# Optimization experiments

Measured on AMD Instinct MI355X. Metric: run time of the kernel, lower is better.

## Reference

```python
"""Hybrid decoder layer: conditioned macaron SwiGLU FFNs around a parallel-branch token mixer.

One layer (DEPTH layers in general), all mixers causal:
  h = x + 0.5 * gate1(c) * SwiGLU_1(adaLN_1(RMSNorm(x), c))
  u = adaLN_2(RMSNorm(h), c)
  [q_sb,k_sb,v_sb | q_dn,k_dn,v_dn,z_dn,b_dn,a_dn | r_sb,r_dn] = u @ W_in   (one combined projection)
  y_sb = Up_sb(StickBreakingAttention(QKNorm(q_sb), QKNorm(k_sb), v_sb))   (8 heads x 64)
  y_dn = Up_dn(GatedDeltaNet(conv+silu(q,k,v), beta, decay, out-gate z))     (4 heads x 128)
  h = h + gate2(c) * W_out(sigmoid(r_sb) * y_sb + sigmoid(r_dn) * y_dn)
  out = h + 0.5 * gate3(c) * SwiGLU_2(adaLN_3(RMSNorm(h), c))
Inputs: x (BATCH, SEQ, D_MODEL), c (BATCH, D_MODEL), per-layer weights stacked on a leading DEPTH axis.
Output: (BATCH, SEQ, D_MODEL).
"""
import jax, jax.numpy as jnp
from jax import lax
import numpy as np

D_MODEL = 1024
BATCH = 8
SEQ = 2048
DEPTH = 1

SB_HEADS = 8
SB_HEAD_DIM = 64
SB_BLOCK = 128
DN_HEADS = 4
DN_KEY_DIM = 128
DN_VALUE_DIM = 128
DN_CONV = 4
DN_CHUNK = 64
D_FF = 2816
N_MOD = 9
EPS = 1e-6

SB_W = SB_HEADS * SB_HEAD_DIM
DN_QK_W = DN_HEADS * DN_KEY_DIM
DN_V_W = DN_HEADS * DN_VALUE_DIM
IN_SPLITS = (SB_W, SB_W, SB_W, DN_QK_W, DN_QK_W, DN_V_W, DN_V_W, DN_HEADS, DN_HEADS, D_MODEL, D_MODEL)
IN_WIDTH = 3 * SB_W + 2 * DN_QK_W + 2 * DN_V_W + 2 * DN_HEADS + 2 * D_MODEL


def rms_norm(x, gain):
    xf = x.astype(jnp.float32)
    y = xf * lax.rsqrt(jnp.mean(xf * xf, axis=-1, keepdims=True) + EPS)
    return (y * gain.astype(jnp.float32)).astype(x.dtype)


def l2_norm(x):
    xf = x.astype(jnp.float32)
    return xf * lax.rsqrt(jnp.sum(xf * xf, axis=-1, keepdims=True) + EPS)


def modulate(x, shift, scale):
    return x * (1.0 + scale) + shift


def swiglu(u, w_in, w_out):
    a, b = jnp.split(u @ w_in, 2, axis=-1)
    return (jax.nn.silu(a) * b) @ w_out


def causal_depthwise_conv(x, w):
    k = w.shape[0]
    return lax.conv_general_dilated(
        x, w[:, None, :].astype(x.dtype), window_strides=(1,), padding=[(k - 1, 0)],
        dimension_numbers=("NWC", "WIO", "NWC"), feature_group_count=x.shape[-1])


def stick_breaking_attention(q, k, v):
    seq = q.shape[2]
    scale = SB_HEAD_DIM ** -0.5
    outs = []
    for blk in range(seq // SB_BLOCK):
        start = blk * SB_BLOCK
        end = start + SB_BLOCK
        qb = q[:, :, start:end]
        kb = k[:, :, :end]
        vb = v[:, :, :end]
        z = jnp.einsum("bhqd,bhkd->bhqk", qb, kb, preferred_element_type=jnp.float32) * scale
        t_pos = start + jnp.arange(SB_BLOCK)[:, None]
        s_pos = jnp.arange(end)[None, :]
        causal = s_pos < t_pos
        log_beta = jax.nn.log_sigmoid(z)
        log_keep = jnp.where(causal, jax.nn.log_sigmoid(-z), 0.0)
        later = lax.cumsum(log_keep, axis=3, reverse=True) - log_keep
        w = jnp.where(causal, jnp.exp(log_beta + later), 0.0)
        outs.append(jnp.einsum("bhqk,bhkd->bhqd", w.astype(v.dtype), vb))
    return jnp.concatenate(outs, axis=2)


def gated_delta_rule_chunked(q, k, v, g, beta):
    bsz, seq, nh, dk = q.shape
    dv = v.shape[-1]
    c = DN_CHUNK
    n = seq // c
    f32 = jnp.float32
    q = q.astype(f32) * (dk ** -0.5)
    chunk = lambda a: a.astype(f32).transpose(0, 2, 1, 3).reshape(bsz, nh, n, c, a.shape[-1])
    q, k, v = chunk(q), chunk(k), chunk(v)
    g = jnp.cumsum(g.astype(f32).transpose(0, 2, 1).reshape(bsz, nh, n, c), axis=-1)
    beta = beta.astype(f32).transpose(0, 2, 1).reshape(bsz, nh, n, c)
    kb = k * beta[..., None]
    vb = v * beta[..., None]
    incl = jnp.tril(jnp.ones((c, c), dtype=bool))
    strict = jnp.tril(jnp.ones((c, c), dtype=bool), -1)
    diff = g[..., :, None] - g[..., None, :]
    decay = jnp.where(incl, jnp.exp(jnp.where(incl, diff, 0.0)), 0.0)
    lower = jnp.where(strict, jnp.einsum("bhnid,bhnjd->bhnij", kb, k) * decay, 0.0)
    rhs = jnp.concatenate([vb, kb * jnp.exp(g)[..., None]], axis=-1)
    sol = lax.linalg.triangular_solve(lower, rhs, left_side=True, lower=True, unit_diagonal=True)
    u, w = sol[..., :dv], sol[..., dv:]
    a_qk = jnp.where(incl, jnp.einsum("bhnid,bhnjd->bhnij", q, k) * decay, 0.0)

    def step(state, inp):
        q_c, k_c, u_c, w_c, g_c, a_c = inp
        v_new = u_c - jnp.matmul(w_c, state)
        o = jnp.matmul(q_c * jnp.exp(g_c)[..., None], state) + jnp.matmul(a_c, v_new)
        g_last = g_c[..., -1]
        k_dec = k_c * jnp.exp(g_last[..., None] - g_c)[..., None]
        state = state * jnp.exp(g_last)[..., None, None] + jnp.einsum("bhcd,bhce->bhde", k_dec, v_new)
        return state, o

    xs = tuple(jnp.moveaxis(a, 2, 0) for a in (q, k, u, w, g, a_qk))
    state0 = jnp.zeros((bsz, nh, dk, dv), f32)
    _, o = lax.scan(step, state0, xs)
    o = jnp.moveaxis(o, 0, 2).reshape(bsz, nh, seq, dv)
    return o.transpose(0, 2, 1, 3)


def hybrid_mixer(u, w_in, g_q_sb, g_k_sb, w_conv, a_log, dt_bias, g_dn_out, w_up_sb, w_up_dn, w_out):
    bsz, seq, _ = u.shape
    offsets = [int(o) for o in np.cumsum(IN_SPLITS)[:-1]]
    (q_sb, k_sb, v_sb, q_dn, k_dn, v_dn, z_dn, b_dn, a_dn, r_sb, r_dn) = jnp.split(u @ w_in, offsets, axis=-1)

    to_heads = lambda t: t.reshape(bsz, seq, SB_HEADS, SB_HEAD_DIM)
    q_a = rms_norm(to_heads(q_sb), g_q_sb).transpose(0, 2, 1, 3)
    k_a = rms_norm(to_heads(k_sb), g_k_sb).transpose(0, 2, 1, 3)
    v_a = to_heads(v_sb).transpose(0, 2, 1, 3)
    y_sb = stick_breaking_attention(q_a, k_a, v_a)
    y_sb = y_sb.transpose(0, 2, 1, 3).reshape(bsz, seq, SB_W) @ w_up_sb

    qkv = jax.nn.silu(causal_depthwise_conv(jnp.concatenate([q_dn, k_dn, v_dn], axis=-1), w_conv))
    q_b, k_b, v_b = jnp.split(qkv, [DN_QK_W, 2 * DN_QK_W], axis=-1)
    q_b = l2_norm(q_b.reshape(bsz, seq, DN_HEADS, DN_KEY_DIM))
    k_b = l2_norm(k_b.reshape(bsz, seq, DN_HEADS, DN_KEY_DIM))
    v_b = v_b.reshape(bsz, seq, DN_HEADS, DN_VALUE_DIM)
    beta = jax.nn.sigmoid(b_dn.astype(jnp.float32))
    g = -jnp.exp(a_log.astype(jnp.float32)) * jax.nn.softplus(a_dn.astype(jnp.float32) + dt_bias.astype(jnp.float32))
    o = gated_delta_rule_chunked(q_b, k_b, v_b, g, beta)
    o = rms_norm(o, g_dn_out) * jax.nn.silu(z_dn.reshape(bsz, seq, DN_HEADS, DN_VALUE_DIM).astype(jnp.float32))
    y_dn = o.reshape(bsz, seq, DN_V_W).astype(u.dtype) @ w_up_dn

    merged = jax.nn.sigmoid(r_sb) * y_sb + jax.nn.sigmoid(r_dn) * y_dn
    return merged @ w_out


def setup_inputs(seed: int = 0) -> dict:
    key = jax.random.key(seed)
    ks = jax.random.split(key, 24)
    nrm = lambda k, shape, fan_in: jax.random.normal(k, shape, jnp.float32) * (fan_in ** -0.5)
    gain = lambda k, shape: 1.0 + 0.02 * jax.random.normal(k, shape, jnp.float32)
    dt = jnp.exp(jax.random.uniform(ks[14], (DEPTH, DN_HEADS), jnp.float32, np.log(1e-3), np.log(1e-1)))
    return {
        "x": jax.random.normal(ks[0], (BATCH, SEQ, D_MODEL), jnp.float32),
        "c": jax.random.normal(ks[1], (BATCH, D_MODEL), jnp.float32),
        "w_ada": nrm(ks[2], (DEPTH, D_MODEL, N_MOD * D_MODEL), D_MODEL),
        "b_ada": 0.02 * jax.random.normal(ks[3], (DEPTH, N_MOD * D_MODEL), jnp.float32),
        "g_ffn1": gain(ks[4], (DEPTH, D_MODEL)),
        "w_ffn1_in": nrm(ks[5], (DEPTH, D_MODEL, 2 * D_FF), D_MODEL),
        "w_ffn1_out": nrm(ks[6], (DEPTH, D_FF, D_MODEL), D_FF),
        "g_mix": gain(ks[7], (DEPTH, D_MODEL)),
        "w_in": nrm(ks[8], (DEPTH, D_MODEL, IN_WIDTH), D_MODEL),
        "g_q_sb": gain(ks[9], (DEPTH, SB_HEAD_DIM)),
        "g_k_sb": gain(ks[10], (DEPTH, SB_HEAD_DIM)),
        "w_conv": nrm(ks[11], (DEPTH, DN_CONV, 2 * DN_QK_W + DN_V_W), DN_CONV),
        "a_log": jnp.log(jax.random.uniform(ks[12], (DEPTH, DN_HEADS), jnp.float32, 1.0, 16.0)),
        "dt_bias": dt + jnp.log(-jnp.expm1(-dt)),
        "g_dn_out": gain(ks[13], (DEPTH, DN_VALUE_DIM)),
        "w_up_sb": nrm(ks[15], (DEPTH, SB_W, D_MODEL), SB_W),
        "w_up_dn": nrm(ks[16], (DEPTH, DN_V_W, D_MODEL), DN_V_W),
        "w_out": nrm(ks[17], (DEPTH, D_MODEL, D_MODEL), D_MODEL),
        "g_ffn2": gain(ks[18], (DEPTH, D_MODEL)),
        "w_ffn2_in": nrm(ks[19], (DEPTH, D_MODEL, 2 * D_FF), D_MODEL),
        "w_ffn2_out": nrm(ks[20], (DEPTH, D_FF, D_MODEL), D_FF),
    }


def reference(x, c, w_ada, b_ada, g_ffn1, w_ffn1_in, w_ffn1_out, g_mix, w_in, g_q_sb, g_k_sb, w_conv,
              a_log, dt_bias, g_dn_out, w_up_sb, w_up_dn, w_out, g_ffn2, w_ffn2_in, w_ffn2_out):
    h = x
    cond = jax.nn.silu(c)
    for l in range(DEPTH):
        mod = cond @ w_ada[l] + b_ada[l]
        sh1, sc1, gt1, sh2, sc2, gt2, sh3, sc3, gt3 = [m[:, None, :] for m in jnp.split(mod, N_MOD, axis=-1)]
        u = modulate(rms_norm(h, g_ffn1[l]), sh1, sc1)
        h = h + 0.5 * gt1 * swiglu(u, w_ffn1_in[l], w_ffn1_out[l])
        u = modulate(rms_norm(h, g_mix[l]), sh2, sc2)
        h = h + gt2 * hybrid_mixer(u, w_in[l], g_q_sb[l], g_k_sb[l], w_conv[l], a_log[l], dt_bias[l],
                                   g_dn_out[l], w_up_sb[l], w_up_dn[l], w_out[l])
        u = modulate(rms_norm(h, g_ffn2[l]), sh3, sc3)
        h = h + 0.5 * gt3 * swiglu(u, w_ffn2_in[l], w_ffn2_out[l])
    return h.astype(x.dtype)
```

## Files before the change

### kernel.hip

```cpp
#include <hip/hip_runtime.h>
#include <hip/hip_cooperative_groups.h>
#include <cstdio>
namespace cg = cooperative_groups;

#define LAS __attribute__((address_space(3)))
typedef unsigned short bf16_t;
typedef short bf16x8 __attribute__((ext_vector_type(8)));
typedef float f32x4 __attribute__((ext_vector_type(4)));
typedef unsigned u32x4 __attribute__((ext_vector_type(4)));
typedef unsigned u32x2 __attribute__((ext_vector_type(2)));
typedef float f32x16 __attribute__((ext_vector_type(16)));
typedef float f32x2 __attribute__((ext_vector_type(2)));
typedef __bf16 nbf16x2 __attribute__((ext_vector_type(2)));

constexpr int T = 16384, D = 1024, SEQ = 2048, NB = 8, FF = 2816, NIN = 5632, INW = 5640, NMOD = 9216;
constexpr int C_QSB = 0, C_KSB = 512, C_VSB = 1024, C_QDN = 1536, C_KDN = 2048, C_VDN = 2560, C_ZDN = 3072, C_RSB = 3584, C_RDN = 4608;
constexpr float EPS = 1e-6f;
constexpr int LDS_BYTES = 131072 + 64;
constexpr size_t MiB = 1024 * 1024;
constexpr size_t WS_MOD = 0, WS_BG = 512 * 1024, WS_SS = 242 * MiB, WS_W = 2 * MiB;
constexpr size_t W_FFIN = WS_W, W_FFOUT = W_FFIN + (size_t)2 * FF * D * 2, W_IN = W_FFOUT + (size_t)D * FF * 2, W_UPSB = W_IN + (size_t)NIN * D * 2,
                 W_UPDN = W_UPSB + (size_t)D * 512 * 2, W_OUT = W_UPDN + (size_t)D * 512 * 2, W_END = W_OUT + (size_t)D * D * 2;
constexpr size_t WS_U = 34 * MiB, WS_P = 66 * MiB;
static_assert(W_END <= WS_U, "weights overflow");
constexpr size_t WS_EGL = 384 * 1024, WS_CTR = 400 * 1024, WS_BAR = 416 * 1024;
constexpr size_t WS_VT = W_FFIN;
static_assert((size_t)T * 512 * 2 <= W_IN - W_FFIN, "Vt overflow");

enum { I_X = 0, I_C, I_WADA, I_BADA, I_GFFN1, I_WFFN1IN, I_WFFN1OUT, I_GMIX, I_WIN, I_GQSB, I_GKSB, I_WCONV, I_ALOG, I_DTBIAS, I_GDNOUT, I_WUPSB, I_WUPDN, I_WOUT, I_GFFN2, I_WFFN2IN, I_WFFN2OUT, N_IN };
struct Params { const float* in[N_IN]; float* out; unsigned char* ws; };

__device__ __forceinline__ float bf_lo(unsigned w) { return __uint_as_float(w << 16); }
__device__ __forceinline__ float bf_hi(unsigned w) { return __uint_as_float(w & 0xffff0000u); }
__device__ __forceinline__ float bf2f(bf16_t b) { return __uint_as_float(((unsigned)b) << 16); }
__device__ __forceinline__ unsigned pk2(float lo, float hi) { unsigned r; asm("v_cvt_pk_bf16_f32 %0, %1, %2" : "=v"(r) : "v"(lo), "v"(hi)); return r; }
__device__ __forceinline__ unsigned cpk2(float lo, float hi) { const f32x2 v = {lo, hi}; return __builtin_bit_cast(unsigned, __builtin_convertvector(v, nbf16x2)); }
__device__ __forceinline__ bf16_t f2bf(float f) { return (bf16_t)(pk2(f, 0.f) & 0xffffu); }
__device__ __forceinline__ float fexp(float x) { return __builtin_amdgcn_exp2f(x * 1.4426950408889634f); }
__device__ __forceinline__ float flog(float x) { return __builtin_amdgcn_logf(x) * 0.6931471805599453f; }
__device__ __forceinline__ float fsigmoid(float x) { return __builtin_amdgcn_rcpf(1.f + fexp(-x)); }
__device__ __forceinline__ float fsilu(float x) { return x * fsigmoid(x); }
// ... 226 lines not shown
    for (int j = 0; j < 4; ++j) { const int n = (lane >> 3) + 8 * j; const LAS float* s = scr + (8 * c) * 33 + n;
        u32x4 o; o.x = pk2(s[0 * 33], s[1 * 33]); o.y = pk2(s[2 * 33], s[3 * 33]); o.z = pk2(s[4 * 33], s[5 * 33]); o.w = pk2(s[6 * 33], s[7 * 33]);
        *(u32x4*)(WT + (size_t)(d0 + n) * ldk + k0 + 8 * c) = o; }
    LDS_WAIT();
}
__device__ __forceinline__ void ffn_weight_items(const float* w_in, const float* w_out, bf16_t* wt_in, bf16_t* wt_out, LAS float* scr, int gw, int ngw, int lane) {
    for (int it = gw; it < 2816 + 1408; it += ngw) {
        if (it < 2816) { const int kb = it / 176, nb = it % 176, d0 = nb * 32, pn = d0 >> 8, bj = (d0 >> 7) & 1, c = d0 & 127, s0 = bj * FF + pn * 128 + c;
            transpose_item(w_in, 2 * FF, s0, kb * 64, wt_in, D, d0, scr, lane); }
        else { const int r = it - 2816, kb = r / 32, nb = r % 32; transpose_item(w_out, D, nb * 32, kb * 64, wt_out, FF, nb * 32, scr, lane); }
    }
}
__device__ __forceinline__ void mixer_weight_items(const Params& p, LAS float* scr, int gw, int ngw, int lane) {
    unsigned char* ws = p.ws;
    for (int it = gw; it < 2816 + 256 + 256 + 512; it += ngw) {
        int r = it;
        if (r < 2816) { const int kb = r / 176, nb = r % 176, d0 = nb * 32, s0 = d0 < C_RSB ? d0 : d0 + 8; transpose_item(p.in[I_WIN], INW, s0, kb * 64, (bf16_t*)(ws + W_IN), D, d0, scr, lane); continue; } r -= 2816;
        if (r < 256) { const int kb = r / 32, nb = r % 32; transpose_item(p.in[I_WUPSB], D, nb * 32, kb * 64, (bf16_t*)(ws + W_UPSB), D, nb * 32, scr, lane); continue; } r -= 256;
        if (r < 256) { const int kb = r / 32, nb = r % 32; transpose_item(p.in[I_WUPDN], D, nb * 32, kb * 64, (bf16_t*)(ws + W_UPSB) + 512, D, nb * 32, scr, lane); continue; } r -= 256;
        { const int kb = r / 32, nb = r % 32; transpose_item(p.in[I_WOUT], D, nb * 32, kb * 64, (bf16_t*)(ws + W_OUT), D, nb * 32, scr, lane); }
    }
}
__device__ __forceinline__ void mod_item(const Params& p, LAS unsigned char* lds, int cb, int tid, int wave, int lane) {
    LAS float* sc = (LAS float*)lds; LAS float* red = (LAS float*)(lds + 32768);
    for (int i = tid; i < NB * D; i += 512) sc[i] = fsilu(p.in[I_C][i]);
    __syncthreads();
    const float* wa = p.in[I_WADA] + cb * 64 + lane;
    float acc[NB];
#pragma unroll
    for (int b = 0; b < NB; ++b) acc[b] = 0.f;
    for (int k = wave * 128; k < wave * 128 + 128; k += 16) {
        float w[16];
#pragma unroll
        for (int e = 0; e < 16; ++e) w[e] = wa[(size_t)(k + e) * NMOD];
#pragma unroll
        for (int b = 0; b < NB; ++b)
#pragma unroll
            for (int e4 = 0; e4 < 4; ++e4) { const f32x4 s = *(const LAS f32x4*)(sc + b * D + k + 4 * e4); acc[b] += s[0] * w[4 * e4] + s[1] * w[4 * e4 + 1] + s[2] * w[4 * e4 + 2] + s[3] * w[4 * e4 + 3]; }
    }
#pragma unroll
    for (int b = 0; b < NB; ++b) red[(wave * NB + b) * 64 + lane] = acc[b];
    __syncthreads();
    { const int b = tid >> 6; float s = p.in[I_BADA][cb * 64 + lane];
#pragma unroll
        for (int w = 0; w < 8; ++w) s += red[(w * NB + b) * 64 + lane];
        ((float*)(p.ws + WS_MOD))[b * NMOD + cb * 64 + lane] = s; }
    __syncthreads();
}

template <bool DN>
__device__ __forceinline__ void norm_mod_phase(const Params& p, LAS unsigned char* lds, const float* src, const float* gain, int midx, bf16_t* dst, int tid, int wave, int lane) {
    const float* mod = (const float*)(p.ws + WS_MOD);
    LAS float* wl = (LAS float*)lds;
    if (DN) { for (int i = tid; i < D * 8; i += 512) { const int k = i >> 3, j = i & 7; wl[8 * k + 4 * (k >> 2) + j] = p.in[I_WIN][(size_t)k * INW + C_RSB + j]; } __syncthreads(); }
    f32x4 g4[4];
#pragma unroll
    for (int j = 0; j < 4; ++j) g4[j] = ((const f32x4*)gain)[lane + 64 * j];
    for (int row = blockIdx.x * 8 + wave; row < T; row += gridDim.x * 8) {
        const int b = row >> 11;
        const f32x4* xr = (const f32x4*)(src + (size_t)row * D) + lane;
        const f32x4* shp = (const f32x4*)(mod + (size_t)b * NMOD + midx * D) + lane; const f32x4* scp = shp + D / 4;
        f32x4 v[4]; float ss = 0.f;
#pragma unroll
        for (int j = 0; j < 4; ++j) { v[j] = xr[64 * j]; ss += (v[j][0] * v[j][0] + v[j][1] * v[j][1]) + (v[j][2] * v[j][2] + v[j][3] * v[j][3]); }
        const float rstd = 1.0f / sqrtf(wave_sum(ss) * (1.f / D) + EPS);
        u32x2* o8 = (u32x2*)(dst + (size_t)row * D) + lane;
        float dot[8];
        if (DN) {
#pragma unroll
            for (int e = 0; e < 8; ++e) dot[e] = 0.f; }
#pragma unroll
        for (int j = 0; j < 4; ++j) { const f32x4 sh = shp[64 * j], sc = scp[64 * j];
            const f32x4 uu = v[j] * rstd * g4[j] * (sc + 1.0f) + sh;
            u32x2 w; w.x = pk2(uu[0], uu[1]); w.y = pk2(uu[2], uu[3]); o8[64 * j] = w;
// ... 6 lines not shown
#pragma unroll
            for (int e = 0; e < 8; ++e) dot[e] = wave_sum(dot[e]);
            float mine = dot[0];
#pragma unroll
            for (int e = 1; e < 8; ++e) mine = (lane == e) ? dot[e] : mine;
            if (lane < 8) { float r;
                if (lane < 4) r = 1.0f / (1.0f + expf(-mine));
                else { const int hh = lane - 4; const float a = mine + p.in[I_DTBIAS][hh]; const float sp = a > 20.f ? a : log1pf(expf(a)); r = -expf(p.in[I_ALOG][hh]) * sp; }
                ((float*)(p.ws + WS_BG))[(size_t)row * 8 + lane] = r; } }
    }
    if (DN) __syncthreads();
}

__device__ __forceinline__ void unpack16(const bf16_t* p, float* f) {
    const u32x4 a = ((const u32x4*)p)[0], b = ((const u32x4*)p)[1];
    f[0] = bf_lo(a.x); f[1] = bf_hi(a.x); f[2] = bf_lo(a.y); f[3] = bf_hi(a.y); f[4] = bf_lo(a.z); f[5] = bf_hi(a.z); f[6] = bf_lo(a.w); f[7] = bf_hi(a.w);
    f[8] = bf_lo(b.x); f[9] = bf_hi(b.x); f[10] = bf_lo(b.y); f[11] = bf_hi(b.y); f[12] = bf_lo(b.z); f[13] = bf_hi(b.z); f[14] = bf_lo(b.w); f[15] = bf_hi(b.w);
}
__device__ __forceinline__ void pack16(bf16_t* p, const float* f) {
    u32x4 a, b; a.x = pk2(f[0], f[1]); a.y = pk2(f[2], f[3]); a.z = pk2(f[4], f[5]); a.w = pk2(f[6], f[7]); b.x = pk2(f[8], f[9]); b.y = pk2(f[10], f[11]); b.z = pk2(f[12], f[13]); b.w = pk2(f[14], f[15]);
    ((u32x4*)p)[0] = a; ((u32x4*)p)[1] = b;
}
__device__ __forceinline__ void prep_phase(const Params& p, int wave, int lane) {
    bf16_t* P = (bf16_t*)(p.ws + WS_P); bf16_t* U = (bf16_t*)(p.ws + WS_U);
    const int ch = 16 * lane;
    float gsb[16], wcv[4][16];
    { const float* gp = (ch < 512 ? p.in[I_GQSB] : p.in[I_GKSB]) + (ch & 63); const float sc = ch < 512 ? 0.18033688011112042f : 1.0f;
#pragma unroll
        for (int e = 0; e < 16; ++e) gsb[e] = gp[e] * sc;
#pragma unroll
        for (int i = 0; i < 4; ++i)
#pragma unroll
            for (int e = 0; e < 16; ++e) wcv[i][e] = p.in[I_WCONV][i * 1536 + ch + e]; }
    for (int row = blockIdx.x * 8 + wave; row < T; row += gridDim.x * 8) {
        const int tl = row & (SEQ - 1);
        { bf16_t* qp = P + (size_t)row * NIN + ch; float f[16]; unpack16(qp, f); float ss = 0.f;
#pragma unroll
            for (int e = 0; e < 16; ++e) ss += f[e] * f[e];
            ss += __shfl_xor(ss, 1); ss += __shfl_xor(ss, 2);
            const float rstd = 1.0f / sqrtf(ss * (1.f / 64.f) + EPS);
#pragma unroll
            for (int e = 0; e < 16; ++e) f[e] = f[e] * rstd * gsb[e];
            pack16(qp, f); }
        { float y[16];
#pragma unroll
            for (int e = 0; e < 16; ++e) y[e] = 0.f;
// ... 20 lines not shown
        for (int e = 0; e < 8; ++e) {
            unsigned o[8];
#pragma unroll
            for (int i = 0; i < 8; ++i) {
                const int p0 = 2 * i, p1 = 2 * i + 1;
                const int k0 = 8 * ((p0 >> 2) & 1) + 4 * (p0 >> 3) + (p0 & 3), k1 = 8 * ((p1 >> 2) & 1) + 4 * (p1 >> 3) + (p1 & 3);
                const unsigned a0 = w[k0][e >> 1], a1 = w[k1][e >> 1];
                const unsigned lo = (e & 1) ? (a0 >> 16) : (a0 & 0xffffu), hi = (e & 1) ? (a1 & 0xffff0000u) : (a1 << 16);
                o[i] = lo | hi; }
            bf16_t* dst = Vt + ((size_t)(b * 8 + hd) * 64 + d0 + e) * SEQ + tl0;
            ((u32x4*)dst)[0] = (u32x4){o[0], o[1], o[2], o[3]}; ((u32x4*)dst)[1] = (u32x4){o[4], o[5], o[6], o[7]}; }
    }
}

__device__ __forceinline__ float xlane32(float x, int hh) {
    const unsigned xi = __builtin_bit_cast(unsigned, x);
    const u32x2 r = __builtin_amdgcn_permlane32_swap(xi, xi, false, false);
    return __builtin_bit_cast(float, hh ? r.x : r.y);
}
template <bool DIAG>
__device__ __forceinline__ void attn_tile(const f32x16& z, const bf16x8 (&vc)[4], f32x16& o0, f32x16& o1, float& R, int ql, int hh) {
    float sg[16], m[16];
#pragma unroll
    for (int i = 0; i < 16; ++i) { const float e = __builtin_amdgcn_exp2f(-z[i]); float sig = __builtin_amdgcn_rcpf(1.0f + e); float mm = e * sig;
        if (DIAG) { const bool act = ((i & 3) + 8 * (i >> 2) + 4 * hh) < ql; sig = act ? sig : 0.f; mm = act ? mm : 1.0f; }
        sg[i] = sig; m[i] = mm; }
    float g[4], gp[4];
#pragma unroll
    for (int bq = 0; bq < 4; ++bq) { g[bq] = (m[4 * bq] * m[4 * bq + 1]) * (m[4 * bq + 2] * m[4 * bq + 3]); gp[bq] = xlane32(g[bq], hh); }
    float outer[4]; float tb = R;
#pragma unroll
    for (int bq = 3; bq >= 0; --bq) { outer[bq] = hh == 0 ? tb * gp[bq] : tb; tb *= g[bq] * gp[bq]; }
    R = tb;
    float w[16];
#pragma unroll
    for (int bq = 0; bq < 4; ++bq) { const float s3 = outer[bq], s2 = s3 * m[4 * bq + 3], s1 = s2 * m[4 * bq + 2], s0 = s1 * m[4 * bq + 1];
        w[4 * bq + 3] = sg[4 * bq + 3] * s3; w[4 * bq + 2] = sg[4 * bq + 2] * s2; w[4 * bq + 1] = sg[4 * bq + 1] * s1; w[4 * bq] = sg[4 * bq] * s0; }
    bf16x8 wf[2];
#pragma unroll
    for (int s2 = 0; s2 < 2; ++s2) { const u32x4 pw = {cpk2(w[8 * s2], w[8 * s2 + 1]), cpk2(w[8 * s2 + 2], w[8 * s2 + 3]), cpk2(w[8 * s2 + 4], w[8 * s2 + 5]), cpk2(w[8 * s2 + 6], w[8 * s2 + 7])}; wf[s2] = __builtin_bit_cast(bf16x8, pw); }
    o0 = __builtin_amdgcn_mfma_f32_32x32x16_bf16(vc[0], wf[0], o0, 0, 0, 0); o0 = __builtin_amdgcn_mfma_f32_32x32x16_bf16(vc[1], wf[1], o0, 0, 0, 0);
    o1 = __builtin_amdgcn_mfma_f32_32x32x16_bf16(vc[2], wf[0], o1, 0, 0, 0); o1 = __builtin_amdgcn_mfma_f32_32x32x16_bf16(vc[3], wf[1], o1, 0, 0, 0);
}
__device__ __forceinline__ void attn_item_mfma(bf16_t* P, const bf16_t* Vt, int bh, int qt, int lane) {
    asm volatile("" : "+v"(lane));
    const int b = bh >> 3, h = bh & 7, ql = lane & 31, hh = lane >> 5, q0 = qt * 32;
    bf16_t* qrow = P + (size_t)(b * SEQ + q0 + ql) * NIN + C_QSB + h * 64;
// ... 6 lines not shown
    float R = 1.0f;
    const bf16_t* kb = P + (size_t)(b * SEQ + ql) * NIN + C_KSB + h * 64 + 8 * hh;
    const bf16_t* vb = Vt + ((size_t)bh * 64 + ql) * SEQ + 8 * hh;
    bf16x8 kf[4], vf[4], vn[4];
#define AT_LOADK(k0_) do { _Pragma("unroll") for (int s = 0; s < 4; ++s) kf[s] = *(const bf16x8*)(kb + (size_t)(k0_) * NIN + 16 * s); } while (0)
#define AT_LOADV(dst, k0_) do { _Pragma("unroll") for (int j = 0; j < 4; ++j) dst[j] = *(const bf16x8*)(vb + (size_t)(j >> 1) * 32 * SEQ + (k0_) + 16 * (j & 1)); } while (0)
#define AT_QK(zz) do { _Pragma("unroll") for (int i = 0; i < 16; ++i) zz[i] = 0.f; _Pragma("unroll") for (int s = 0; s < 4; ++s) zz = __builtin_amdgcn_mfma_f32_32x32x16_bf16(kf[s], qf[s], zz, 0, 0, 0); } while (0)
    f32x16 zc, zn;
    AT_LOADK(q0); AT_LOADV(vf, q0);
    AT_QK(zc);
    { const int k1 = (qt > 0 ? qt - 1 : 0) * 32; AT_LOADK(k1); AT_LOADV(vn, k1); }
    { AT_QK(zn);
      const int k2 = (qt > 1 ? qt - 2 : 0) * 32; AT_LOADK(k2);
      attn_tile<true>(zc, vf, o0, o1, R, ql, hh);
      zc = zn;
#pragma unroll
      for (int j = 0; j < 4; ++j) vf[j] = vn[j];
      const int k1 = (qt > 1 ? qt - 2 : 0) * 32; AT_LOADV(vn, k1); }
#pragma unroll 1
    for (int kt = qt - 1; kt >= 0; --kt) {
        AT_QK(zn);
        const int k2 = (kt > 1 ? kt - 2 : 0) * 32; AT_LOADK(k2);
        attn_tile<false>(zc, vf, o0, o1, R, ql, hh);
        zc = zn;
#pragma unroll
        for (int j = 0; j < 4; ++j) vf[j] = vn[j];
        AT_LOADV(vn, k2);
    }
#undef AT_LOADK
#undef AT_LOADV
#undef AT_QK
#pragma unroll
    for (int bq = 0; bq < 4; ++bq) {
        u32x2 w0 = {cpk2(o0[4 * bq], o0[4 * bq + 1]), cpk2(o0[4 * bq + 2], o0[4 * bq + 3])}, w1 = {cpk2(o1[4 * bq], o1[4 * bq + 1]), cpk2(o1[4 * bq + 2], o1[4 * bq + 3])};
        *(u32x2*)(qrow + 8 * bq + 4 * hh) = w0; *(u32x2*)(qrow + 32 + 8 * bq + 4 * hh) = w1; }
}
__device__ __forceinline__ size_t slotU(size_t t0, int h, int colbase, int f) { return (t0 + (size_t)(f >> 7)) * D + colbase + h * 128 + (f & 127); }
__device__ __forceinline__ size_t slotP(size_t t0, int h, int colbase, int f) { return (t0 + (size_t)(f >> 7)) * NIN + colbase + h * 128 + (f & 127); }
__device__ __forceinline__ int permpos(int x) { const int k = x & 15; return (x & ~15) + 8 * ((k >> 2) & 1) + 4 * (k >> 3) + (k & 3); }
__device__ __forceinline__ int crow(int r, int hh) { return (r & 3) + 8 * (r >> 2) + 4 * hh; }
__device__ __forceinline__ bf16x8 pack8(const f32x16& x, int s2) {
    const u32x4 pw = {cpk2(x[8 * s2], x[8 * s2 + 1]), cpk2(x[8 * s2 + 2], x[8 * s2 + 3]), cpk2(x[8 * s2 + 4], x[8 * s2 + 5]), cpk2(x[8 * s2 + 6], x[8 * s2 + 7])};
    return __builtin_bit_cast(bf16x8, pw);
}
#define MFMA32(a, b, c) __builtin_amdgcn_mfma_f32_32x32x16_bf16((a), (b), (c), 0, 0, 0)
constexpr int PT = 72, PQ = 136, PL = 68, PB = 40;
// ... 141 lines not shown
#pragma unroll
            for (int kk = 0; kk < 4; ++kk) if (it == 1 || kk < 2) { const LAS bf16_t* ap = AQ + (32 * it + ql) * PT + 16 * kk + 4 * hh;
                const u32x2 lo = *(const LAS u32x2*)ap, hi = *(const LAS u32x2*)(ap + 8); const u32x4 af = {lo.x, lo.y, hi.x, hi.y};
                ra[it] = MFMA32(__builtin_bit_cast(bf16x8, af), xb[kk], ra[it]); } }
        if (!isW) {
#pragma unroll
            for (int jt = 0; jt < 2; ++jt)
#pragma unroll
                for (int bq = 0; bq < 4; ++bq) { const int f = col * 64 + 32 * jt + 8 * bq + 4 * hh;
                    *(u32x2*)(U + slotU(t0, h, 0, f)) = (u32x2){cpk2(xa[jt][4 * bq], xa[jt][4 * bq + 1]), cpk2(xa[jt][4 * bq + 2], xa[jt][4 * bq + 3])};
                    *(u32x2*)(U + slotU(t0, h, 512, f)) = (u32x2){cpk2(ra[jt][4 * bq], ra[jt][4 * bq + 1]), cpk2(ra[jt][4 * bq + 2], ra[jt][4 * bq + 3])}; }
        } else {
            const int pc = permpos(col);
#pragma unroll
            for (int jt = 0; jt < 2; ++jt)
#pragma unroll
                for (int r = 0; r < 16; ++r) { const int tok = 32 * jt + crow(r, hh);
                    P[(t0 + tok) * NIN + C_QDN + h * 128 + pc] = f2bf(-xa[jt][r]);
                    P[(t0 + tok) * NIN + C_KDN + h * 128 + pc] = f2bf(bf2f(qS[tok * PQ + col]) * fexp(gcS[tok]) - ra[jt][r]); }
        }
    }
    __syncthreads();
}
constexpr int SC_PW = 136, SC_PK = 72, SC_NW = 0, SC_Q2 = 64 * SC_PW * 2, SC_KD = 2 * 64 * SC_PW * 2, SC_STAGE = 2 * 64 * SC_PW * 2 + 128 * SC_PK * 2;
static_assert(2 * SC_STAGE <= 131072, "scan LDS");
__device__ __forceinline__ void gdn_scan_block(const Params& p, LAS unsigned char* lds, int bh, int tid, int wave, int lane) {
    asm volatile("" : "+v"(tid), "+v"(lane));
    bf16_t* P = (bf16_t*)(p.ws + WS_P); const bf16_t* U = (const bf16_t*)(p.ws + WS_U); const float* EGL = (const float*)(p.ws + WS_EGL);
    const int b = bh >> 2, h = bh & 3, ql = lane & 31, hh = lane >> 5;
    const size_t tb = (size_t)b * SEQ;
    if (wave >= 4) {
        const int lt = tid - 256;
        u32x4 r[12];
#define SC_LOAD(n_) do { const size_t t0_ = tb + (size_t)(n_) * 64; _Pragma("unroll") for (int i = 0; i < 4; ++i) { const int c = lt + 256 * i, row = c >> 4, c8 = (c & 15) * 8; \
            const bf16_t* g_ = P + (t0_ + row) * NIN + h * 128 + c8; r[i] = *(const u32x4*)(g_ + C_QDN); r[4 + i] = *(const u32x4*)(g_ + C_KDN); r[8 + i] = *(const u32x4*)(g_ + C_VSB); } } while (0)
#define SC_STORE(st_) do { LAS unsigned char* s_ = lds + (st_) * SC_STAGE; _Pragma("unroll") for (int i = 0; i < 4; ++i) { const int c = lt + 256 * i, row = c >> 4, c8 = (c & 15) * 8; \
            *(LAS u32x4*)(s_ + SC_NW + (row * SC_PW + c8) * 2) = r[i]; *(LAS u32x4*)(s_ + SC_Q2 + (row * SC_PW + c8) * 2) = r[4 + i]; \
            *(LAS u32x4*)(s_ + SC_KD + ((2 * row + (c8 >> 6)) * SC_PK + (c8 & 63)) * 2) = r[8 + i]; } } while (0)
        SC_LOAD(0); SC_STORE(0);
        __syncthreads();
#pragma unroll 1
        for (int n = 0; n < 32; ++n) {
            if (n + 1 < 32) { SC_LOAD(n + 1); SC_STORE((n + 1) & 1); }
            __syncthreads();
        }
#undef SC_LOAD
#undef SC_STORE
    } else {
        const int col = 32 * wave + ql;
        f32x16 S[4];
#pragma unroll
        for (int rt = 0; rt < 4; ++rt)
#pragma unroll
            for (int r = 0; r < 16; ++r) S[rt][r] = 0.f;
        u32x2 pu[8], po[8];
#define SC_PRE(n_) do { const size_t t0_ = tb + (size_t)(n_) * 64; _Pragma("unroll") for (int jt = 0; jt < 2; ++jt) _Pragma("unroll") for (int bq = 0; bq < 4; ++bq) { const int f = col * 64 + 32 * jt + 8 * bq + 4 * hh; \
            pu[jt * 4 + bq] = *(const u32x2*)(U + slotU(t0_, h, 0, f)); po[jt * 4 + bq] = *(const u32x2*)(U + slotU(t0_, h, 512, f)); } } while (0)
        SC_PRE(0);
        __syncthreads();
#pragma unroll 1
        for (int n = 0; n < 32; ++n) {
            const size_t t0 = tb + (size_t)n * 64;
            const float egl = EGL[bh * 32 + n];
            const LAS unsigned char* st = lds + (n & 1) * SC_STAGE;
            bf16x8 Sb[8];
#pragma unroll
            for (int rt = 0; rt < 4; ++rt) { Sb[2 * rt] = pack8(S[rt], 0); Sb[2 * rt + 1] = pack8(S[rt], 1); }
            f32x16 vn[2], oa[2];
#pragma unroll
            for (int jt = 0; jt < 2; ++jt)
#pragma unroll
                for (int bq = 0; bq < 4; ++bq) { const u32x2 uw = pu[jt * 4 + bq], ow = po[jt * 4 + bq];
                    vn[jt][4 * bq] = bf_lo(uw.x); vn[jt][4 * bq + 1] = bf_hi(uw.x); vn[jt][4 * bq + 2] = bf_lo(uw.y); vn[jt][4 * bq + 3] = bf_hi(uw.y);
                    oa[jt][4 * bq] = bf_lo(ow.x); oa[jt][4 * bq + 1] = bf_hi(ow.x); oa[jt][4 * bq + 2] = bf_lo(ow.y); oa[jt][4 * bq + 3] = bf_hi(ow.y); }
            if (n + 1 < 32) SC_PRE(n + 1);
#pragma unroll
            for (int jt = 0; jt < 2; ++jt) { const LAS unsigned char* wr_ = st + ((32 * jt + ql) * SC_PW + 8 * hh) * 2;
#pragma unroll
                for (int ks = 0; ks < 8; ++ks) { vn[jt] = MFMA32(*(const LAS bf16x8*)(wr_ + SC_NW + 32 * ks), Sb[ks], vn[jt]); oa[jt] = MFMA32(*(const LAS bf16x8*)(wr_ + SC_Q2 + 32 * ks), Sb[ks], oa[jt]); } }
            bf16x8 vb[4] = {pack8(vn[0], 0), pack8(vn[0], 1), pack8(vn[1], 0), pack8(vn[1], 1)};
#pragma unroll
            for (int rt = 0; rt < 4; ++rt) {
#pragma unroll
                for (int r = 0; r < 16; ++r) S[rt][r] *= egl;
                const LAS unsigned char* kr_ = st + SC_KD + ((32 * rt + ql) * SC_PK + 8 * hh) * 2;
#pragma unroll
                for (int ks = 0; ks < 4; ++ks) S[rt] = MFMA32(*(const LAS bf16x8*)(kr_ + 32 * ks), vb[ks], S[rt]); }
#pragma unroll
            for (int jt = 0; jt < 2; ++jt)
#pragma unroll
                for (int r = 0; r < 16; ++r) P[(t0 + 32 * jt + crow(r, hh)) * NIN + C_VDN + h * 128 + col] = f2bf(oa[jt][r]);
            __syncthreads();
        }
#undef SC_PRE
    }
}
__device__ __forceinline__ void gdn_finalize_phase(const Params& p, int wave, int lane) {
    bf16_t* P = (bf16_t*)(p.ws + WS_P);
    const int c0 = (lane & 15) * 8;
    float gg[8];
#pragma unroll
    for (int e = 0; e < 8; ++e) gg[e] = p.in[I_GDNOUT][c0 + e];
    for (int row = blockIdx.x * 8 + wave; row < T; row += gridDim.x * 8) {
        bf16_t* op = P + (size_t)row * NIN + C_VDN + lane * 8; const bf16_t* zp = P + (size_t)row * NIN + C_ZDN + lane * 8;
        const u32x4 ow = *(const u32x4*)op, zw = *(const u32x4*)zp;
        const float o[8] = {bf_lo(ow.x), bf_hi(ow.x), bf_lo(ow.y), bf_hi(ow.y), bf_lo(ow.z), bf_hi(ow.z), bf_lo(ow.w), bf_hi(ow.w)};
        const float z[8] = {bf_lo(zw.x), bf_hi(zw.x), bf_lo(zw.y), bf_hi(zw.y), bf_lo(zw.z), bf_hi(zw.z), bf_lo(zw.w), bf_hi(zw.w)};
        float ss = 0.f;
#pragma unroll
        for (int e = 0; e < 8; ++e) ss += o[e] * o[e];
        ss += __shfl_xor(ss, 1); ss += __shfl_xor(ss, 2); ss += __shfl_xor(ss, 4); ss += __shfl_xor(ss, 8);
        const float rstd = 1.0f / sqrtf(ss * (1.f / 128.f) + EPS);
        float r[8];
#pragma unroll
        for (int e = 0; e < 8; ++e) r[e] = o[e] * rstd * gg[e] * fsilu(z[e]);
        u32x4 w; w.x = pk2(r[0], r[1]); w.y = pk2(r[2], r[3]); w.z = pk2(r[4], r[5]); w.w = pk2(r[6], r[7]);
        *(u32x4*)op = w;
    }
}

// ... 58 lines not shown
    __syncthreads();
}

#ifndef PHMASK
#define PHMASK 0xFFFF
#endif
#define PH(n) ((PHMASK >> (n)) & 1)
#ifndef PROBE
#define PROBE 0
#endif
#define REP(g) for (int _rep = 0; _rep < ((PROBE == (g)) ? 2 : 1); ++_rep)
__global__ void __launch_bounds__(512, 2) fwd_megakernel(Params p) {
    extern __shared__ __attribute__((aligned(16))) unsigned char lds_raw[];
    LAS unsigned char* lds = (LAS unsigned char*)lds_raw;
    cg::grid_group grid = cg::this_grid();
    const int tid = threadIdx.x, lane = tid & 63, wave = __builtin_amdgcn_readfirstlane(tid >> 6);
    const int G = gridDim.x, gw = wave * G + blockIdx.x, ngw = G * 8;
    unsigned char* ws = p.ws;
    bf16_t* U = (bf16_t*)(ws + WS_U); bf16_t* P = (bf16_t*)(ws + WS_P);
    const float* mod = (const float*)(ws + WS_MOD);
    LAS float* scr = (LAS float*)(lds + wave * 16384);

    unsigned* barw = (unsigned*)(ws + WS_BAR);
    volatile LAS unsigned* bst = (volatile LAS unsigned*)(lds + 131072);
    if (tid < 2) bst[tid] = 0u;
    __syncthreads();
    if (p.ws == nullptr) grid.sync();
    const XcdBarrier xbar = xcd_barrier_post(barw, bst);
    REP(1) { if (PH(0)) for (int it = blockIdx.x; it < NMOD / 64; it += G) mod_item(p, lds, it, tid, wave, lane);
    if (PH(0)) ffn_weight_items(p.in[I_WFFN1IN], p.in[I_WFFN1OUT], (bf16_t*)(ws + W_FFIN), (bf16_t*)(ws + W_FFOUT), scr, gw, ngw, lane);
    if (PH(0)) mixer_weight_items(p, scr, gw, ngw, lane); __syncthreads(); }
    xcd_barrier(xbar);
    if (PROBE == 3) for (int i = 0; i < 16; ++i) xcd_barrier(xbar);
    REP(1) if (PH(1)) norm_mod_phase<false>(p, lds, p.in[I_X], p.in[I_GFFN1], 0, U, tid, wave, lane);
    xcd_barrier(xbar);
    REP(2) if (PH(2)) run_gemm(lds, U, D, (const bf16_t*)(ws + W_FFIN), 2 * FF, D, EpiSwiGLU{P, FF});
    xcd_barrier(xbar);
    REP(2) if (PH(3)) run_gemm(lds, P, FF, (const bf16_t*)(ws + W_FFOUT), D, FF, EpiResid{p.in[I_X], p.out, mod + 2 * D, 0.5f});
    xcd_barrier(xbar);
    REP(1) if (PH(4)) norm_mod_phase<true>(p, lds, p.out, p.in[I_GMIX], 3, U, tid, wave, lane);
    xcd_barrier(xbar);
    REP(2) if (PH(5)) run_gemm(lds, U, D, (const bf16_t*)(ws + W_IN), NIN, D, EpiBf16{P, NIN});
    xcd_barrier(xbar);
    if (PH(6)) prep_phase(p, wave, lane);
    xcd_barrier(xbar);
    if (PH(7)) for (int it = blockIdx.x; it < 1024; it += G) gdn_chunk_prep(p, lds, it, tid, wave, lane);
    xcd_barrier(xbar);
// ... 43 lines not shown
```

Measured before the change: 1.317 ms.

## Stage GDN scan inputs and outputs through LDS and early-exit stick-breaking loop

The gated delta-net scan is restructured so the producer waves also load the U/V tiles and write the scan output back to global memory. Both go through new LDS buffers, with double-buffered register prefetch two chunks ahead. Compute waves now only read LDS and interleave fragment reads with MFMAs, and the output store to global becomes coalesced. The stick-breaking attention loop breaks once every lane's remaining mass R is exactly zero, and the exp2 argument is clamped to keep that state finite. LDS use grows to 160 KB and extra barriers are added per chunk, which may hurt occupancy or add sync cost.

```diff
diff --git a/kernel.hip b/kernel.hip
--- a/kernel.hip
+++ b/kernel.hip
@@ -16,7 +16,7 @@
 constexpr int T = 16384, D = 1024, SEQ = 2048, NB = 8, FF = 2816, NIN = 5632, INW = 5640, NMOD = 9216;
 constexpr int C_QSB = 0, C_KSB = 512, C_VSB = 1024, C_QDN = 1536, C_KDN = 2048, C_VDN = 2560, C_ZDN = 3072, C_RSB = 3584, C_RDN = 4608;
 constexpr float EPS = 1e-6f;
-constexpr int LDS_BYTES = 131072 + 64;
+constexpr int LDS_BYTES = 163840, BST_OFF = LDS_BYTES - 64;
 constexpr size_t MiB = 1024 * 1024;
 constexpr size_t WS_MOD = 0, WS_BG = 512 * 1024, WS_SS = 242 * MiB, WS_W = 2 * MiB;
 constexpr size_t W_FFIN = WS_W, W_FFOUT = W_FFIN + (size_t)2 * FF * D * 2, W_IN = W_FFOUT + (size_t)D * FF * 2, W_UPSB = W_IN + (size_t)NIN * D * 2,
@@ -289,6 +289,7 @@
     }
 }
 __device__ __forceinline__ void mod_item(const Params& p, LAS unsigned char* lds, int cb, int tid, int wave, int lane) {
+    asm volatile("" : "+v"(tid), "+v"(lane));
     LAS float* sc = (LAS float*)lds; LAS float* red = (LAS float*)(lds + 32768);
     for (int i = tid; i < NB * D; i += 512) sc[i] = fsilu(p.in[I_C][i]);
     __syncthreads();
@@ -317,6 +318,7 @@
 
 template <bool DN>
 __device__ __forceinline__ void norm_mod_phase(const Params& p, LAS unsigned char* lds, const float* src, const float* gain, int midx, bf16_t* dst, int tid, int wave, int lane) {
+    asm volatile("" : "+v"(tid), "+v"(lane));
     const float* mod = (const float*)(p.ws + WS_MOD);
     LAS float* wl = (LAS float*)lds;
     if (DN) { for (int i = tid; i < D * 8; i += 512) { const int k = i >> 3, j = i & 7; wl[8 * k + 4 * (k >> 2) + j] = p.in[I_WIN][(size_t)k * INW + C_RSB + j]; } __syncthreads(); }
@@ -369,6 +371,7 @@
     ((u32x4*)p)[0] = a; ((u32x4*)p)[1] = b;
 }
 __device__ __forceinline__ void prep_phase(const Params& p, int wave, int lane) {
+    asm volatile("" : "+v"(lane));
     bf16_t* P = (bf16_t*)(p.ws + WS_P); bf16_t* U = (bf16_t*)(p.ws + WS_U);
     const int ch = 16 * lane;
     float gsb[16], wcv[4][16];
@@ -435,7 +438,7 @@
 __device__ __forceinline__ void attn_tile(const f32x16& z, const bf16x8 (&vc)[4], f32x16& o0, f32x16& o1, float& R, int ql, int hh) {
     float sg[16], m[16];
 #pragma unroll
-    for (int i = 0; i < 16; ++i) { const float e = __builtin_amdgcn_exp2f(-z[i]); float sig = __builtin_amdgcn_rcpf(1.0f + e); float mm = e * sig;
+    for (int i = 0; i < 16; ++i) { const float e = __builtin_amdgcn_exp2f(fminf(-z[i], 80.0f)); float sig = __builtin_amdgcn_rcpf(1.0f + e); float mm = e * sig;
         if (DIAG) { const bool act = ((i & 3) + 8 * (i >> 2) + 4 * hh) < ql; sig = act ? sig : 0.f; mm = act ? mm : 1.0f; }
         sg[i] = sig; m[i] = mm; }
     float g[4], gp[4];
@@ -488,6 +491,7 @@
         AT_QK(zn);
         const int k2 = (kt > 1 ? kt - 2 : 0) * 32; AT_LOADK(k2);
         attn_tile<false>(zc, vf, o0, o1, R, ql, hh);
+        if (__builtin_amdgcn_ballot_w64(R != 0.0f) == 0ull) break;
         zc = zn;
 #pragma unroll
         for (int j = 0; j < 4; ++j) vf[j] = vn[j];
@@ -675,80 +679,110 @@
     }
     __syncthreads();
 }
-constexpr int SC_PW = 136, SC_PK = 72, SC_NW = 0, SC_Q2 = 64 * SC_PW * 2, SC_KD = 2 * 64 * SC_PW * 2, SC_STAGE = 2 * 64 * SC_PW * 2 + 128 * SC_PK * 2;
-static_assert(2 * SC_STAGE <= 131072, "scan LDS");
+constexpr int SC_PW = 136, SC_PK = 72, SC_NW = 0, SC_Q2 = 64 * SC_PW * 2, SC_KD = 2 * 64 * SC_PW * 2, SC_STAGE = 2 * 64 * SC_PW * 2 + 128 * SC_PK * 2, SC_OS = 2 * SC_STAGE,
+              SC_US = SC_OS + 64 * SC_PW * 2, SC_OI = SC_US + 128 * SC_PK * 2, SC_END = SC_OI + 128 * SC_PK * 2;
+static_assert(SC_END <= BST_OFF, "scan LDS");
 __device__ __forceinline__ void gdn_scan_block(const Params& p, LAS unsigned char* lds, int bh, int tid, int wave, int lane) {
     asm volatile("" : "+v"(tid), "+v"(lane));
     bf16_t* P = (bf16_t*)(p.ws + WS_P); const bf16_t* U = (const bf16_t*)(p.ws + WS_U); const float* EGL = (const float*)(p.ws + WS_EGL);
     const int b = bh >> 2, h = bh & 3, ql = lane & 31, hh = lane >> 5;
     const size_t tb = (size_t)b * SEQ;
+    LAS bf16_t* oS = (LAS bf16_t*)(lds + SC_OS);
     if (wave >= 4) {
-        const int lt = tid - 256;
-        u32x4 r[12];
-#define SC_LOAD(n_) do { const size_t t0_ = tb + (size_t)(n_) * 64; _Pragma("unroll") for (int i = 0; i < 4; ++i) { const int c = lt + 256 * i, row = c >> 4, c8 = (c & 15) * 8; \
-            const bf16_t* g_ = P + (t0_ + row) * NIN + h * 128 + c8; r[i] = *(const u32x4*)(g_ + C_QDN); r[4 + i] = *(const u32x4*)(g_ + C_KDN); r[8 + i] = *(const u32x4*)(g_ + C_VSB); } } while (0)
-#define SC_STORE(st_) do { LAS unsigned char* s_ = lds + (st_) * SC_STAGE; _Pragma("unroll") for (int i = 0; i < 4; ++i) { const int c = lt + 256 * i, row = c >> 4, c8 = (c & 15) * 8; \
+        int lt = tid - 256, ftok = lt >> 2, fseg = lt & 3;
+        u32x4 ra[20], rb[20];
+#define SC_LOAD(r, n_) do { const size_t t0_ = tb + (size_t)(n_) * 64; _Pragma("unroll") for (int i = 0; i < 4; ++i) { const int c = lt + 256 * i, row = c >> 4, c8 = (c & 15) * 8; \
+            const bf16_t* g_ = P + (t0_ + row) * NIN + h * 128 + c8; const bf16_t* u_ = U + (t0_ + row) * D + h * 128 + c8; \
+            r[i] = *(const u32x4*)(g_ + C_QDN); r[4 + i] = *(const u32x4*)(g_ + C_KDN); r[8 + i] = *(const u32x4*)(g_ + C_VSB); r[12 + i] = *(const u32x4*)u_; r[16 + i] = *(const u32x4*)(u_ + 512); } } while (0)
+#define SC_STORE(r, st_) do { LAS unsigned char* s_ = lds + (st_) * SC_STAGE; _Pragma("unroll") for (int i = 0; i < 4; ++i) { const int c = lt + 256 * i, row = c >> 4, c8 = (c & 15) * 8; \
             *(LAS u32x4*)(s_ + SC_NW + (row * SC_PW + c8) * 2) = r[i]; *(LAS u32x4*)(s_ + SC_Q2 + (row * SC_PW + c8) * 2) = r[4 + i]; \
             *(LAS u32x4*)(s_ + SC_KD + ((2 * row + (c8 >> 6)) * SC_PK + (c8 & 63)) * 2) = r[8 + i]; } } while (0)
-        SC_LOAD(0); SC_STORE(0);
+#define SC_STOREU(r) do { _Pragma("unroll") for (int i = 0; i < 4; ++i) { const int c = lt + 256 * i, row = c >> 4, c8 = (c & 15) * 8; const int o_ = ((2 * row + (c8 >> 6)) * SC_PK + (c8 & 63)) * 2; \
+            *(LAS u32x4*)(lds + SC_US + o_) = r[12 + i]; *(LAS u32x4*)(lds + SC_OI + o_) = r[16 + i]; } } while (0)
+#define SC_FIN(m_) do { bf16_t* orow = P + (tb + (size_t)(m_) * 64 + ftok) * NIN + h * 128 + fseg * 32 + C_VDN; \
+            _Pragma("unroll") for (int i = 0; i < 4; ++i) *(u32x4*)(orow + 8 * i) = *(const LAS u32x4*)(oS + ftok * SC_PW + fseg * 32 + 8 * i); } while (0)
+        SC_LOAD(ra, 0); SC_STORE(ra, 0); SC_STOREU(ra); SC_LOAD(ra, 1);
+        __syncthreads();
+#pragma unroll 1
+        for (int n = 0; n < 32; n += 2) {
+            asm volatile("" : "+v"(lt), "+v"(ftok), "+v"(fseg));
+            if (n + 2 < 32) SC_LOAD(rb, n + 2);
+            SC_STORE(ra, 1);
+            if (n > 0) SC_FIN(n - 1);
+            __syncthreads();
+            SC_STOREU(ra);
+            __syncthreads();
+            if (n + 3 < 32) SC_LOAD(ra, n + 3);
+            if (n + 2 < 32) SC_STORE(rb, 0);
+            SC_FIN(n);
+            __syncthreads();
+            if (n + 2 < 32) SC_STOREU(rb);
+            __syncthreads();
+        }
+        SC_FIN(31);
+#undef SC_LOAD
+#undef SC_STORE
+#undef SC_STOREU
+#undef SC_FIN
+    } else {
+        const int col = 32 * wave + ql;
+        f32x16 S[4];
+#pragma unroll
+        for (int rt = 0; rt < 4; ++rt)
+#pragma unroll
+            for (int r = 0; r < 16; ++r) S[rt][r] = 0.f;
+        const float eglv = EGL[bh * 32 + ql];
         __syncthreads();
 #pragma unroll 1
         for (int n = 0; n < 32; ++n) {
-            if (n + 1 < 32) { SC_LOAD(n + 1); SC_STORE((n + 1) & 1); }
+            const float egl = __builtin_bit_cast(float, __builtin_amdgcn_readlane(__builtin_bit_cast(int, eglv), n));
+            const LAS unsigned char* st = lds + (n & 1) * SC_STAGE;
+            f32x16 vn[2], oa[2];
+            { const LAS unsigned char* up_ = lds + SC_US + (col * SC_PK + 4 * hh) * 2; const LAS unsigned char* op_ = lds + SC_OI + (col * SC_PK + 4 * hh) * 2;
+#pragma unroll
+              for (int jt = 0; jt < 2; ++jt)
+#pragma unroll
+                for (int bq = 0; bq < 4; ++bq) { const u32x2 uw = *(const LAS u32x2*)(up_ + (32 * jt + 8 * bq) * 2), ow = *(const LAS u32x2*)(op_ + (32 * jt + 8 * bq) * 2);
+                    vn[jt][4 * bq] = bf_lo(uw.x); vn[jt][4 * bq + 1] = bf_hi(uw.x); vn[jt][4 * bq + 2] = bf_lo(uw.y); vn[jt][4 * bq + 3] = bf_hi(uw.y);
+                    oa[jt][4 * bq] = bf_lo(ow.x); oa[jt][4 * bq + 1] = bf_hi(ow.x); oa[jt][4 * bq + 2] = bf_lo(ow.y); oa[jt][4 * bq + 3] = bf_hi(ow.y); } }
+            const LAS unsigned char* w0_ = st + (ql * SC_PW + 8 * hh) * 2; const LAS unsigned char* w1_ = w0_ + 32 * SC_PW * 2;
+            const LAS unsigned char* kd_ = st + SC_KD + (ql * SC_PK + 8 * hh) * 2;
+            bf16x8 fa[4], fb[4];
+#define SC_RD4(dst, ptr) do { _Pragma("unroll") for (int i_ = 0; i_ < 4; ++i_) dst[i_] = *(const LAS bf16x8*)((ptr) + 32 * i_); } while (0)
+#define SC_MM4(acc, fr, bb) do { _Pragma("unroll") for (int i_ = 0; i_ < 4; ++i_) acc = MFMA32(fr[i_], bb[i_], acc); __builtin_amdgcn_sched_barrier(0); } while (0)
+            SC_RD4(fa, w0_ + SC_NW); SC_RD4(fb, w1_ + SC_NW);
+            { bf16x8 sb[4] = {pack8(S[0], 0), pack8(S[0], 1), pack8(S[1], 0), pack8(S[1], 1)};
+              SC_MM4(vn[0], fa, sb); SC_RD4(fa, w0_ + SC_Q2);
+              SC_MM4(vn[1], fb, sb); SC_RD4(fb, w1_ + SC_Q2);
+              SC_MM4(oa[0], fa, sb); SC_RD4(fa, w0_ + SC_NW + 128);
+              SC_MM4(oa[1], fb, sb); SC_RD4(fb, w1_ + SC_NW + 128); }
+            { bf16x8 sb[4] = {pack8(S[2], 0), pack8(S[2], 1), pack8(S[3], 0), pack8(S[3], 1)};
+              SC_MM4(vn[0], fa, sb); SC_RD4(fa, w0_ + SC_Q2 + 128);
+              SC_MM4(vn[1], fb, sb); SC_RD4(fb, w1_ + SC_Q2 + 128);
+              bf16x8 vb[4] = {pack8(vn[0], 0), pack8(vn[0], 1), pack8(vn[1], 0), pack8(vn[1], 1)};
+              SC_MM4(oa[0], fa, sb); SC_RD4(fa, kd_);
+              SC_MM4(oa[1], fb, sb); SC_RD4(fb, kd_ + 32 * SC_PK * 2);
+#pragma unroll
+              for (int rt = 0; rt < 4; ++rt)
+#pragma unroll
+                  for (int r = 0; r < 16; ++r) S[rt][r] *= egl;
+              SC_MM4(S[0], fa, vb); SC_RD4(fa, kd_ + 64 * SC_PK * 2);
+              SC_MM4(S[1], fb, vb); SC_RD4(fb, kd_ + 96 * SC_PK * 2);
+              SC_MM4(S[2], fa, vb);
+              SC_MM4(S[3], fb, vb); }
+#undef SC_RD4
+#undef SC_MM4
+            __syncthreads();
+#pragma unroll
+            for (int jt = 0; jt < 2; ++jt)
+#pragma unroll
+                for (int r = 0; r < 16; ++r) oS[(32 * jt + crow(r, hh)) * SC_PW + col] = f2bf(oa[jt][r]);
             __syncthreads();
         }
-#undef SC_LOAD
-#undef SC_STORE
-    } else {
-        const int col = 32 * wave + ql;
-        f32x16 S[4];
-#pragma unroll
-        for (int rt = 0; rt < 4; ++rt)
-#pragma unroll
-            for (int r = 0; r < 16; ++r) S[rt][r] = 0.f;
-        u32x2 pu[8], po[8];
-#define SC_PRE(n_) do { const size_t t0_ = tb + (size_t)(n_) * 64; _Pragma("unroll") for (int jt = 0; jt < 2; ++jt) _Pragma("unroll") for (int bq = 0; bq < 4; ++bq) { const int f = col * 64 + 32 * jt + 8 * bq + 4 * hh; \
-            pu[jt * 4 + bq] = *(const u32x2*)(U + slotU(t0_, h, 0, f)); po[jt * 4 + bq] = *(const u32x2*)(U + slotU(t0_, h, 512, f)); } } while (0)
-        SC_PRE(0);
-        __syncthreads();
-#pragma unroll 1
-        for (int n = 0; n < 32; ++n) {
-            const size_t t0 = tb + (size_t)n * 64;
-            const float egl = EGL[bh * 32 + n];
-            const LAS unsigned char* st = lds + (n & 1) * SC_STAGE;
-            bf16x8 Sb[8];
-#pragma unroll
-            for (int rt = 0; rt < 4; ++rt) { Sb[2 * rt] = pack8(S[rt], 0); Sb[2 * rt + 1] = pack8(S[rt], 1); }
-            f32x16 vn[2], oa[2];
-#pragma unroll
-            for (int jt = 0; jt < 2; ++jt)
-#pragma unroll
-                for (int bq = 0; bq < 4; ++bq) { const u32x2 uw = pu[jt * 4 + bq], ow = po[jt * 4 + bq];
-                    vn[jt][4 * bq] = bf_lo(uw.x); vn[jt][4 * bq + 1] = bf_hi(uw.x); vn[jt][4 * bq + 2] = bf_lo(uw.y); vn[jt][4 * bq + 3] = bf_hi(uw.y);
-                    oa[jt][4 * bq] = bf_lo(ow.x); oa[jt][4 * bq + 1] = bf_hi(ow.x); oa[jt][4 * bq + 2] = bf_lo(ow.y); oa[jt][4 * bq + 3] = bf_hi(ow.y); }
-            if (n + 1 < 32) SC_PRE(n + 1);
-#pragma unroll
-            for (int jt = 0; jt < 2; ++jt) { const LAS unsigned char* wr_ = st + ((32 * jt + ql) * SC_PW + 8 * hh) * 2;
-#pragma unroll
-                for (int ks = 0; ks < 8; ++ks) { vn[jt] = MFMA32(*(const LAS bf16x8*)(wr_ + SC_NW + 32 * ks), Sb[ks], vn[jt]); oa[jt] = MFMA32(*(const LAS bf16x8*)(wr_ + SC_Q2 + 32 * ks), Sb[ks], oa[jt]); } }
-            bf16x8 vb[4] = {pack8(vn[0], 0), pack8(vn[0], 1), pack8(vn[1], 0), pack8(vn[1], 1)};
-#pragma unroll
-            for (int rt = 0; rt < 4; ++rt) {
-#pragma unroll
-                for (int r = 0; r < 16; ++r) S[rt][r] *= egl;
-                const LAS unsigned char* kr_ = st + SC_KD + ((32 * rt + ql) * SC_PK + 8 * hh) * 2;
-#pragma unroll
-                for (int ks = 0; ks < 4; ++ks) S[rt] = MFMA32(*(const LAS bf16x8*)(kr_ + 32 * ks), vb[ks], S[rt]); }
-#pragma unroll
-            for (int jt = 0; jt < 2; ++jt)
-#pragma unroll
-                for (int r = 0; r < 16; ++r) P[(t0 + 32 * jt + crow(r, hh)) * NIN + C_VDN + h * 128 + col] = f2bf(oa[jt][r]);
-            __syncthreads();
-        }
-#undef SC_PRE
     }
 }
 __device__ __forceinline__ void gdn_finalize_phase(const Params& p, int wave, int lane) {
+    asm volatile("" : "+v"(lane));
     bf16_t* P = (bf16_t*)(p.ws + WS_P);
     const int c0 = (lane & 15) * 8;
     float gg[8];
@@ -853,7 +887,7 @@
     LAS float* scr = (LAS float*)(lds + wave * 16384);
 
     unsigned* barw = (unsigned*)(ws + WS_BAR);
-    volatile LAS unsigned* bst = (volatile LAS unsigned*)(lds + 131072);
+    volatile LAS unsigned* bst = (volatile LAS unsigned*)(lds + BST_OFF);
     if (tid < 2) bst[tid] = 0u;
     __syncthreads();
     if (p.ws == nullptr) grid.sync();
```

Result: faster. 1.224 ms (-7.1%).
